# Performance work log

Measured on AMD Instinct MI355X. Metric: run time of the kernel, lower is better.

## Reference

```python
import math
import jax, jax.numpy as jnp
from jax import lax

D_MODEL = 1024
BATCH = 8
SEQ = 2048
DEPTH = 4
DEC_BATCH = 128
DEC_SEQ = 8

N_EVEN = (DEPTH + 1) // 2
N_ODD = DEPTH // 2
CONV_W = 4
NORM_EPS = 1e-6
RWKV_HEADS = 8
RWKV_HD = 64
RWKV_W = RWKV_HEADS * RWKV_HD
DECAY_LORA = 64
AAA_LORA = 64
GATE_LORA = 128
RWKV_PROJ = 3 * RWKV_W + DECAY_LORA + AAA_LORA + GATE_LORA
RWKV_GN_EPS = 64e-5
GDN_HEADS = 4
GDN_HD = 128
GDN_W = GDN_HEADS * GDN_HD
GDN_QKV = 3 * GDN_W
GDN_PROJ = GDN_QKV + GDN_W + 2 * GDN_HEADS
GDN_CHUNK = 64
EVEN_PROJ = RWKV_PROJ + GDN_PROJ
MIX_W = RWKV_W + GDN_W
LRU_W = D_MODEL
LRU_HEADS = 8
LRU_BW = LRU_W // LRU_HEADS
LRU_C = 8.0
D_FF = 4 * D_MODEL


def rmsnorm(x, w, eps=NORM_EPS):
    xf = x.astype(jnp.float32)
    y = xf * lax.rsqrt(jnp.mean(xf * xf, -1, keepdims=True) + eps)
    return (y * w.astype(jnp.float32)).astype(x.dtype)


def l2norm(x, eps=1e-6):
    xf = x.astype(jnp.float32)
    return xf * lax.rsqrt(jnp.sum(xf * xf, -1, keepdims=True) + eps)


def causal_conv(x, buf, w):
    T = x.shape[1]
    xp = jnp.concatenate([buf.astype(x.dtype), x], axis=1)
    y = sum(w[j] * xp[:, j:j + T] for j in range(CONV_W))
    return y, xp[:, T:]


def wkv7_scan(r, w, k, v, a, b, S0):
    def step(S, inp):
        r_t, w_t, k_t, v_t, a_t, b_t = inp
        sa = jnp.einsum('bhvk,bhk->bhv', S, a_t)
        S = S * w_t[:, :, None, :] + sa[..., None] * b_t[:, :, None, :] + v_t[..., None] * k_t[:, :, None, :]
        return S, jnp.einsum('bhvk,bhk->bhv', S, r_t)
    xs = tuple(jnp.swapaxes(t, 0, 1) for t in (r, w, k, v, a, b))
    S, y = lax.scan(step, S0, xs)
    return jnp.swapaxes(y, 0, 1), S


def rwkv7_mix(p, prev, mu, w0, w2, a0, a2, g2, k_k, k_a, r_k, ln_w, ln_b, S0):
    B, T, _ = p.shape
    f32 = jnp.float32
    shifted = jnp.concatenate([prev[:, None].astype(p.dtype), p[:, :-1]], axis=1)
    xs = p + mu * (shifted - p)
    o1, o2, o3 = RWKV_W, 2 * RWKV_W, 3 * RWKV_W
    o4 = o3 + DECAY_LORA
    o5 = o4 + AAA_LORA
    r, k, v = xs[..., :o1], xs[..., o1:o2], xs[..., o2:o3]
    xw, xa, xg = xs[..., o3:o4], xs[..., o4:o5], xs[..., o5:]
    w_log = -jax.nn.softplus(-(w0 + jnp.tanh(xw) @ w2).astype(f32)) - 0.5
    decay = jnp.exp(-jnp.exp(w_log))
    a = jax.nn.sigmoid((a0 + xa @ a2).astype(f32))
    g = jax.nn.sigmoid(xg) @ g2
    heads = lambda t: t.astype(f32).reshape(B, T, RWKV_HEADS, RWKV_HD)
    hk = lambda t: t.astype(f32).reshape(RWKV_HEADS, RWKV_HD)
    r, k, v, decay, a = heads(r), heads(k), heads(v), heads(decay), heads(a)
    kk = l2norm(k * hk(k_k))
    k = k * (1.0 + (a - 1.0) * hk(k_a))
    y, S = wkv7_scan(r, decay, k, v, -kk, kk * a, S0.astype(f32))
    mean = jnp.mean(y, -1, keepdims=True)
    var = jnp.mean(jnp.square(y - mean), -1, keepdims=True)
    y = (y - mean) * lax.rsqrt(var + RWKV_GN_EPS) * hk(ln_w) + hk(ln_b)
    y = y + jnp.sum(r * k * r_k.astype(f32), -1, keepdims=True) * v
    out = y.reshape(B, T, RWKV_W).astype(p.dtype) * g
    return out, S, p[:, -1]


def gated_delta_chunked(q, k, v, g, beta, S0):
    B, T, H, _ = q.shape
    C = min(GDN_CHUNK, T)
    pad = (-T) % C
    N = (T + pad) // C

    def chunks(t):
        t = jnp.pad(t, [(0, 0), (0, pad)] + [(0, 0)] * (t.ndim - 2))
        t = t.reshape((B, N, C) + t.shape[2:])
        perm = (1, 0, 3, 2, 4) if t.ndim == 5 else (1, 0, 3, 2)
        return t.transpose(perm)

    q, k, v, g, beta = chunks(q), chunks(k), chunks(v), chunks(g), chunks(beta)
    gc = jnp.cumsum(g, axis=-1)
    kb = k * beta[..., None]
    vb = v * beta[..., None]
    idx = jnp.arange(C)
    incl = idx[:, None] >= idx[None, :]
    strict = idx[:, None] > idx[None, :]
    diff = gc[..., :, None] - gc[..., None, :]
    decay = jnp.where(incl, jnp.exp(jnp.where(incl, diff, 0.0)), 0.0)
    L = jnp.where(strict, jnp.einsum('nbhid,nbhjd->nbhij', kb, k) * decay, 0.0)
    eye = jnp.broadcast_to(jnp.eye(C, dtype=L.dtype), L.shape)
    Tinv = lax.linalg.triangular_solve(eye + L, eye, left_side=True, lower=True, unit_diagonal=True)
    u = jnp.einsum('nbhij,nbhjd->nbhid', Tinv, vb)
    w = jnp.einsum('nbhij,nbhjd->nbhid', Tinv, kb * jnp.exp(gc)[..., None])
    qk = jnp.where(incl, jnp.einsum('nbhid,nbhjd->nbhij', q, k) * decay, 0.0)

    def step(S, inp):
        q_c, k_c, u_c, w_c, qk_c, gc_c = inp
        v_new = u_c - jnp.einsum('bhck,bhkv->bhcv', w_c, S)
        o = jnp.einsum('bhck,bhkv->bhcv', q_c * jnp.exp(gc_c)[..., None], S) + jnp.einsum('bhij,bhjv->bhiv', qk_c, v_new)
        g_last = gc_c[..., -1:]
        S = S * jnp.exp(g_last)[..., None] + jnp.einsum('bhck,bhcv->bhkv', k_c * jnp.exp(g_last - gc_c)[..., None], v_new)
        return S, o

    S, o = lax.scan(step, S0, (q, k, u, w, qk, gc))
    o = o.transpose(1, 0, 3, 2, 4).reshape(B, N * C, H, -1)[:, :T]
    return o, S


def gdn_mix(p, buf, conv_w, A_log, dt_bias, norm_w, S0):
    B, T, _ = p.shape
    f32 = jnp.float32
    qkv, new_buf = causal_conv(p[..., :GDN_QKV], buf, conv_w)
    qkv = jax.nn.silu(qkv)
    z = p[..., GDN_QKV:GDN_QKV + GDN_W]
    b_raw = p[..., GDN_QKV + GDN_W:GDN_QKV + GDN_W + GDN_HEADS]
    a_raw = p[..., GDN_QKV + GDN_W + GDN_HEADS:]
    heads = lambda t: t.reshape(B, T, GDN_HEADS, GDN_HD)
    q = l2norm(heads(qkv[..., :GDN_W])) * (GDN_HD ** -0.5)
    k = l2norm(heads(qkv[..., GDN_W:2 * GDN_W]))
    v = heads(qkv[..., 2 * GDN_W:]).astype(f32)
    beta = jax.nn.sigmoid(b_raw.astype(f32))
    g = -jnp.exp(A_log.astype(f32)) * jax.nn.softplus(a_raw.astype(f32) + dt_bias.astype(f32))
    o, S = gated_delta_chunked(q, k, v, g, beta, S0.astype(f32))
    o = o * lax.rsqrt(jnp.mean(o * o, -1, keepdims=True) + NORM_EPS) * norm_w.astype(f32)
    o = o * jax.nn.silu(heads(z).astype(f32))
    return o.reshape(B, T, GDN_W).astype(p.dtype), S, new_buf


def lru_mix(xn, w_in, conv_w, conv_b, wa, ba, wi, bi, L, h0, buf):
    B, T, _ = xn.shape
    f32 = jnp.float32
    proj = xn @ w_in
    gate_branch, xb = proj[..., :LRU_W], proj[..., LRU_W:]
    xc, new_buf = causal_conv(xb, buf, conv_w)
    xc = xc + conv_b
    xh = xc.reshape(B, T, LRU_HEADS, LRU_BW)
    r = jax.nn.sigmoid((jnp.einsum('bthi,hij->bthj', xh, wa) + ba).astype(f32))
    i = jax.nn.sigmoid((jnp.einsum('bthi,hij->bthj', xh, wi) + bi).astype(f32))
    log_a = -LRU_C * r * jax.nn.softplus(-L.astype(f32))
    mult = jnp.sqrt(-jnp.expm1(2.0 * log_a))
    a = jnp.exp(log_a).reshape(B, T, LRU_W)
    bvals = (mult * i * xh.astype(f32)).reshape(B, T, LRU_W)
    bvals = bvals.at[:, 0].add(a[:, 0] * h0.astype(f32))

    def comb(c1, c2):
        a1, b1 = c1
        a2, b2 = c2
        return a1 * a2, a2 * b1 + b2

    _, h = lax.associative_scan(comb, (a, bvals), axis=1)
    y = h.astype(xn.dtype) * jax.nn.gelu(gate_branch, approximate=True)
    return y, h[:, -1], new_buf


def sq_relu_mlp(x, up, down):
    return jnp.square(jax.nn.relu(x @ up)) @ down


def setup_inputs(seed: int = 0) -> dict:
    key = jax.random.key(seed)
    ks = jax.random.split(key, 48)
    f32 = jnp.float32

    def nrm(i, shape, scale):
        return jax.random.normal(ks[i], shape, f32) * scale

    def uni(i, shape, lo, hi):
        return jax.random.uniform(ks[i], shape, f32, lo, hi)

    dt = jnp.exp(uni(26, (N_EVEN, GDN_HEADS), math.log(1e-3), math.log(1e-1)))
    a_base = uni(36, (N_ODD, LRU_HEADS, LRU_BW), 0.9, 0.999)
    s = a_base ** (1.0 / LRU_C)
    return {
        'x_prompt': nrm(0, (BATCH, SEQ, D_MODEL), 1.0),
        'x_sample': nrm(1, (DEC_BATCH, DEC_SEQ, D_MODEL), 1.0),
        'state_rwkv': nrm(2, (N_EVEN, DEC_BATCH, RWKV_HEADS, RWKV_HD, RWKV_HD), 0.3),
        'state_rwkv_shift': nrm(3, (N_EVEN, DEC_BATCH, RWKV_PROJ), 1.0),
        'state_gdn': nrm(4, (N_EVEN, DEC_BATCH, GDN_HEADS, GDN_HD, GDN_HD), 0.3),
        'state_gdn_conv': nrm(5, (N_EVEN, DEC_BATCH, CONV_W - 1, GDN_QKV), 1.0),
        'state_lru': nrm(6, (N_ODD, DEC_BATCH, LRU_W), 0.5),
        'state_lru_conv': nrm(7, (N_ODD, DEC_BATCH, CONV_W - 1, LRU_W), 1.0),
        'norm_mix': 1.0 + nrm(8, (DEPTH, D_MODEL), 0.02),
        'norm_mlp': 1.0 + nrm(9, (DEPTH, D_MODEL), 0.02),
        'norm_final': 1.0 + nrm(10, (D_MODEL,), 0.02),
        'w_in_even': nrm(11, (N_EVEN, D_MODEL, EVEN_PROJ), D_MODEL ** -0.5),
        'w_out_even': nrm(12, (N_EVEN, MIX_W, D_MODEL), MIX_W ** -0.5),
        'rwkv_mu': uni(13, (N_EVEN, RWKV_PROJ), 0.0, 1.0),
        'rwkv_w0': uni(14, (N_EVEN, RWKV_W), -6.0, 0.0),
        'rwkv_w2': nrm(15, (N_EVEN, DECAY_LORA, RWKV_W), 0.5 * DECAY_LORA ** -0.5),
        'rwkv_a0': nrm(16, (N_EVEN, RWKV_W), 0.1),
        'rwkv_a2': nrm(17, (N_EVEN, AAA_LORA, RWKV_W), 0.5 * AAA_LORA ** -0.5),
        'rwkv_g2': nrm(18, (N_EVEN, GATE_LORA, RWKV_W), GATE_LORA ** -0.5),
        'rwkv_k_k': 0.85 + nrm(19, (N_EVEN, RWKV_W), 0.05),
        'rwkv_k_a': 1.0 + nrm(20, (N_EVEN, RWKV_W), 0.05),
        'rwkv_r_k': nrm(21, (N_EVEN, RWKV_HEADS, RWKV_HD), 0.1),
        'rwkv_ln_w': 1.0 + nrm(22, (N_EVEN, RWKV_W), 0.02),
        'rwkv_ln_b': nrm(23, (N_EVEN, RWKV_W), 0.02),
        'gdn_conv_w': nrm(24, (N_EVEN, CONV_W, GDN_QKV), CONV_W ** -0.5),
        'gdn_A_log': jnp.log(uni(25, (N_EVEN, GDN_HEADS), 1.0, 16.0)),
        'gdn_dt_bias': dt + jnp.log(-jnp.expm1(-dt)),
        'gdn_norm_w': 1.0 + nrm(27, (N_EVEN, GDN_HD), 0.02),
        'w_in_odd': nrm(28, (N_ODD, D_MODEL, 2 * LRU_W), D_MODEL ** -0.5),
        'w_out_odd': nrm(29, (N_ODD, LRU_W, D_MODEL), LRU_W ** -0.5),
        'lru_conv_w': nrm(30, (N_ODD, CONV_W, LRU_W), CONV_W ** -0.5),
        'lru_conv_b': nrm(31, (N_ODD, LRU_W), 0.02),
# ... rest of the reference not shown
```

## Files before the change

kernel.hip:

```cpp
#include <hip/hip_runtime.h>
#include <hip/hip_cooperative_groups.h>
#include <cstdio>
#include <cstdint>
namespace cg = cooperative_groups;
#define DUPMASK 0ull
#define EXTRA_SYNCS 0
namespace pg8 {
#define PG8_LAS __attribute__((address_space(3)))
typedef unsigned short bf16_t;
typedef short bf16x8 __attribute__((ext_vector_type(8)));
typedef float f32x4 __attribute__((ext_vector_type(4)));
typedef unsigned u32x4 __attribute__((ext_vector_type(4)));
constexpr int BM = 256, BK = 64, HALF = 128, HTB = HALF * BK * 2  , STAGE_BYTES = 8 * HTB, NXCD = 8, WGM = 8;

__host__ __device__ __forceinline__ int lds_byte(int r, int c) { const int st = (r >> 4) * 2 + (c >> 5), rr = r & 15, cc = c & 31, ob = rr * 64 + cc * 2; return st * 1024 + (ob ^ (((ob >> 9) & 1) << 5)); }
__host__ __device__ __forceinline__ void stage_rc(int b, int& R, int& C) { const int st = b / 1024, sb = b % 1024, swz = sb ^ (((sb >> 9) & 1) << 5); R = (st >> 1) * 16 + swz / 64; C = (st & 1) * 32 + (swz % 64) / 2; }
__host__ __device__ __forceinline__ int perm32(int rho) { const int n = rho >> 4, i = rho & 15; return 8 * (i >> 2) + 4 * n + (i & 3); }

struct Unit { int pm, pn, kofs, nt, atomic; };
struct Gemm { const bf16_t* A; const bf16_t* Bt; int M, N, K; };

struct StaticOrder {
    int nM, nN, nwg, G, c, ntK;
    __host__ __device__ void init(int M, int N, int G_, int c_, int K_) { nM = M / BM; nN = N / BM; nwg = nM * nN; G = G_; c = c_; ntK = K_ / BK; }
// ... 581 lines not shown
        }
        asm volatile("" ::: "memory");
        {
            bf16x8 ax[4];
#pragma unroll
            for (int ks = 0; ks < 4; ++ks) ax[ks] = *(const LAS bf16x8*)(LIN + fr * RP_LINS + 128 + ks * 32 + fq * 8);
#pragma unroll
            for (int nt = 0; nt < 4; ++nt) { const int n = h * 64 + fr * 4 + nt;
                bf16x8 Bg[4];
#pragma unroll
                for (int ks = 0; ks < 4; ++ks) Bg[ks] = *(const bf16x8*)(G2T + n * 128 + ks * 32 + fq * 8);
                pg8::f32x4 z = {0.f, 0.f, 0.f, 0.f};
                ag[nt] = __builtin_amdgcn_mfma_f32_16x16x32_bf16(ax[0], Bg[0], z, 0, 0, 0);
#pragma unroll
                for (int ks = 1; ks < 4; ++ks) ag[nt] = __builtin_amdgcn_mfma_f32_16x16x32_bf16(ax[ks], Bg[ks], ag[nt], 0, 0, 0);
            }
        }
        asm volatile("" ::: "memory");
        const int c0 = h * 64 + fr * 4;
#define LD4(dst, p) do { const v2u w_ = *(const LAS v2u*)(p); dst[0] = bflo(w_.x); dst[1] = bfhi(w_.x); dst[2] = bflo(w_.y); dst[3] = bfhi(w_.y); } while (0)
#define LDF4(dst, p) do { const f32x4 w_ = *(const LAS f32x4*)(p); dst[0] = w_.x; dst[1] = w_.y; dst[2] = w_.z; dst[3] = w_.w; } while (0)
#pragma unroll
        for (int j = 0; j < 4; ++j) {
            const int tk = fq * 4 + j; const size_t m = (size_t)(m0 + tk);
            const bool sfirst = !prompt && ((tk & 7) == 0);
            float r4[4], k4[4], v4[4], pr[4], pk[4], pv[4], cm[4];
            LD4(r4, TILE + (tk + 1) * RPROJ + c0); LD4(k4, TILE + (tk + 1) * RPROJ + 512 + c0); LD4(v4, TILE + (tk + 1) * RPROJ + 1024 + c0);
            if (sfirst) { LDF4(pr, SH + (tk >> 3) * RPROJ + c0); LDF4(pk, SH + (tk >> 3) * RPROJ + 512 + c0); LDF4(pv, SH + (tk >> 3) * RPROJ + 1024 + c0); }
            else { LD4(pr, TILE + tk * RPROJ + c0); LD4(pk, TILE + tk * RPROJ + 512 + c0); LD4(pv, TILE + tk * RPROJ + 1024 + c0); }
            float xr[4], xk[4], xv[4], av[4], k2[4], krw[4]; float ssq = 0.f;
            LDF4(cm, CST + c0);
#pragma unroll
            for (int nt = 0; nt < 4; ++nt) xr[nt] = r4[nt] + cm[nt] * (pr[nt] - r4[nt]);
            LDF4(cm, CST + 512 + c0);
#pragma unroll
            for (int nt = 0; nt < 4; ++nt) xk[nt] = k4[nt] + cm[nt] * (pk[nt] - k4[nt]);
            LDF4(cm, CST + 1024 + c0);
#pragma unroll
            for (int nt = 0; nt < 4; ++nt) xv[nt] = v4[nt] + cm[nt] * (pv[nt] - v4[nt]);
            LDF4(cm, CST + 2560 + c0);
#pragma unroll
            for (int nt = 0; nt < 4; ++nt) { krw[nt] = xk[nt] * cm[nt]; ssq += krw[nt] * krw[nt]; }
            LDF4(cm, CST + 2048 + c0);
#pragma unroll
            for (int nt = 0; nt < 4; ++nt) av[nt] = sigmoidf_(cm[nt] + aa[nt][j]);
            LDF4(cm, CST + 3072 + c0);
#pragma unroll
            for (int nt = 0; nt < 4; ++nt) k2[nt] = xk[nt] * (1.0f + (av[nt] - 1.0f) * cm[nt]);
            ssq = allsum16(ssq);
            const float rn = rsqrtf(ssq + 1e-6f);
            float br = 0.f, kr = 0.f, rk = 0.f, w0v[4], rkv[4];
            LDF4(w0v, CST + 1536 + c0); LDF4(rkv, CST + 3584 + c0);
            float ou[4], oa[4], ob[4], ok[4], ow[4], og[4];
#pragma unroll
            for (int nt = 0; nt < 4; ++nt) {
                const float kk = krw[nt] * rn, bb = kk * av[nt], r = xr[nt];
                const float ew = 0.6065306597126334f * sigmoidf_(w0v[nt] + aw[nt][j]); const float dec = __expf(-ew);
                ob[nt] = bf2f((bf16)f2bf(bb)); ok[nt] = bf2f((bf16)f2bf(k2[nt]));
                br += ob[nt] * r; kr += ok[nt] * r; rk += r * k2[nt] * rkv[nt];
                ou[nt] = 1.0f - dec; oa[nt] = -kk; ow[nt] = dec * r; og[nt] = ag[nt][j]; }
            const size_t o = m * RW + c0;
#define ST4(ARR, f) do { v2u w_; w_.x = pk2(f[0], f[1]); w_.y = pk2(f[2], f[3]); *(v2u*)(ARR + o) = w_; } while (0)
            ST4(RU, ou); ST4(RA, oa); ST4(RB, ob); ST4(RK, ok); ST4(RWR, ow); ST4(RV, xv); ST4(RG, og);
#undef ST4
            br = allsum16(br); kr = allsum16(kr); rk = allsum16(rk);
            if (fr == 0) *(f32x4*)(RSC + (m * 8 + h) * 4) = (f32x4){br, kr, rk, 0.f};
        }
#undef LD4
#undef LDF4
        if (prompt) { if ((m0 & (TP - 1)) == TP - 16) { float* o = C.out + O_SH_P + ((size_t)i * NB + (m0 >> 11)) * RPROJ; for (int cc = tid; cc < RPROJ; cc += NTHR) o[cc] = bf2f(TILE[16 * RPROJ + cc]); } }
        else { float* o = C.out + O_SH_S + ((size_t)i * SB + sb) * RPROJ; for (int cc = tid; cc < 2 * RPROJ; cc += NTHR) { const int s = cc >= RPROJ ? 1 : 0; o[cc] = bf2f(TILE[(8 + 8 * s) * RPROJ + (cc - s * RPROJ)]); } }
        __syncthreads();
    }
}

__device__ __forceinline__ void unpack8(v4u c, float (&f)[8]) { f[0] = bflo(c.x); f[1] = bfhi(c.x); f[2] = bflo(c.y); f[3] = bfhi(c.y); f[4] = bflo(c.z); f[5] = bfhi(c.z); f[6] = bflo(c.w); f[7] = bfhi(c.w); }
__device__ __forceinline__ v4u pack8(const float (&f)[8]) { v4u o; o.x = pk2(f[0], f[1]); o.y = pk2(f[2], f[3]); o.z = pk2(f[4], f[5]); o.w = pk2(f[6], f[7]); return o; }
__device__ __forceinline__ void phase_gdn_prep(Ctx& C, int i) {
    PHASE_IDS
    LAS float* cwl = (LAS float*)C.lds;
    const bf16* PG = (const bf16*)(C.ws + WS_PROJ);
    bf16* GQ = (bf16*)(C.ws + WS_GQ); bf16* GK = (bf16*)(C.ws + WS_GK); bf16* GV = (bf16*)(C.ws + WS_GV); bf16* GZ = (bf16*)(C.ws + WS_GZ);
    float* GSC = (float*)(C.ws + WS_GSC); const float* P8 = (const float*)(C.ws + WS_P8);
    const float* cw = C.in[24] + (size_t)i * 4 * GQKV; const float* A_log = C.in[25] + i * GH; const float* dtb = C.in[26] + i * GH;
    for (int e = tid; e < 4 * GQKV; e += NTHR) cwl[e] = cw[e];
    __syncthreads();
    for (int tile = C.bid; tile < M / 8; tile += C.G) {
        const int m = tile * 8 + wave; const bool prompt = m < MP;
        const int t = prompt ? (m & (TP - 1)) : ((m - MP) & 7); const int b = prompt ? (m >> 11) : ((m - MP) >> 3);
        const bool last = prompt ? (t == TP - 1) : (t == 7);
        const bf16* P = PG + (size_t)m * GPR;
        const float* cs = C.in[5] + ((size_t)i * SB + (prompt ? 0 : b)) * 3 * GQKV;
        float* go = prompt ? C.out + O_GC_P + ((size_t)i * NB + b) * 3 * GQKV : C.out + O_GC_S + ((size_t)i * SB + b) * 3 * GQKV;
        float val[3][8];
#pragma unroll
        for (int blk = 0; blk < 3; ++blk) {
            const int col0 = blk * 512 + lane * 8;
            float xr[4][8];
            unpack8(*(const v4u*)(P + col0), xr[0]);
#pragma unroll
            for (int j = 1; j < 4; ++j) {
                if (t - j >= 0) unpack8(*(const v4u*)(P - (size_t)j * GPR + col0), xr[j]);
                else if (prompt) {
#pragma unroll
                    for (int e = 0; e < 8; ++e) xr[j][e] = 0.f; }
                else { const f32x4 a = *(const f32x4*)(cs + (3 + t - j) * GQKV + col0), c4 = *(const f32x4*)(cs + (3 + t - j) * GQKV + col0 + 4);
                    xr[j][0] = a.x; xr[j][1] = a.y; xr[j][2] = a.z; xr[j][3] = a.w; xr[j][4] = c4.x; xr[j][5] = c4.y; xr[j][6] = c4.z; xr[j][7] = c4.w; }
            }
#pragma unroll
            for (int h4 = 0; h4 < 2; ++h4) {
                const f32x4 w0 = *(const LAS f32x4*)(cwl + col0 + h4 * 4), w1 = *(const LAS f32x4*)(cwl + GQKV + col0 + h4 * 4), w2 = *(const LAS f32x4*)(cwl + 2 * GQKV + col0 + h4 * 4), w3 = *(const LAS f32x4*)(cwl + 3 * GQKV + col0 + h4 * 4);
#pragma unroll
                for (int e = 0; e < 4; ++e) { const int ee = h4 * 4 + e; val[blk][ee] = siluf_(w0[e] * xr[3][ee] + w1[e] * xr[2][ee] + w2[e] * xr[1][ee] + w3[e] * xr[0][ee]); }
            }
            if (last) {
#pragma unroll
                for (int j = 0; j < 3; ++j) { *(f32x4*)(go + j * GQKV + col0) = (f32x4){xr[2 - j][0], xr[2 - j][1], xr[2 - j][2], xr[2 - j][3]}; *(f32x4*)(go + j * GQKV + col0 + 4) = (f32x4){xr[2 - j][4], xr[2 - j][5], xr[2 - j][6], xr[2 - j][7]}; }
            }
        }
        float sq = 0.f, sk = 0.f;
#pragma unroll
        for (int e = 0; e < 8; ++e) { sq += val[0][e] * val[0][e]; sk += val[1][e] * val[1][e]; }
        sq = allsum16(sq); sk = allsum16(sk);
        const float nq = rsqrtf(sq + 1e-6f) * 0.08838834764831845f, nk = rsqrtf(sk + 1e-6f);
        float qh[8], kh[8];
#pragma unroll
        for (int e = 0; e < 8; ++e) { qh[e] = val[0][e] * nq; kh[e] = val[1][e] * nk; }
        const v4u qp = pack8(qh), kp = pack8(kh);
        const size_t o = (size_t)m * GW + lane * 8;
        *(v4u*)(GQ + o) = qp; *(v4u*)(GK + o) = kp; *(v4u*)(GV + o) = pack8(val[2]);
        float qr[8], kr[8]; unpack8(qp, qr); unpack8(kp, kr);
        float qk = 0.f;
#pragma unroll
        for (int e = 0; e < 8; ++e) qk += qr[e] * kr[e];
        qk = allsum16(qk);
        float z[8]; unpack8(*(const v4u*)(P + GQKV + lane * 8), z);
#pragma unroll
        for (int e = 0; e < 8; ++e) z[e] = siluf_(z[e]);
        *(v4u*)(GZ + o) = pack8(z);
        if ((lane & 15) == 0) { const int hh = lane >> 4;
            const float braw = P8[(size_t)m * 8 + hh], araw = P8[(size_t)m * 8 + 4 + hh];
            const float g = -__expf(A_log[hh]) * softplusf_(araw + dtb[hh]);
            *(f32x4*)(GSC + ((size_t)m * 4 + hh) * 4) = (f32x4){__expf(g), sigmoidf_(braw), qk, 0.f}; }
    }
}

__device__ __forceinline__ void bf8_to_lds(LAS float* dst, v4u c) {
    *(LAS f32x4*)dst = (f32x4){bflo(c.x), bfhi(c.x), bflo(c.y), bfhi(c.y)};
    *(LAS f32x4*)(dst + 4) = (f32x4){bflo(c.z), bfhi(c.z), bflo(c.w), bfhi(c.w)};
}

__device__ __forceinline__ f32x2 fma2(f32x2 a, f32x2 b, f32x2 c) { return __builtin_elementwise_fma(a, b, c); }
constexpr int SCAN_UNR = 4;
constexpr int GVS = 132, GVEC = 16 * 2 * GVS;
struct ROps { f32x4 u, a, b, k, w; float v; f32x2 sc; };
__device__ __forceinline__ ROps r_ld(const LAS float* B, int t, int kq, int vidx) {
    ROps o; const LAS float* V = B + t * 320 + kq * 4;
    o.u = *(const LAS f32x4*)V; o.a = *(const LAS f32x4*)(V + 64); o.b = *(const LAS f32x4*)(V + 128); o.k = *(const LAS f32x4*)(V + 192); o.w = *(const LAS f32x4*)(V + 256);
    o.v = B[5120 + t * 16 + vidx]; o.sc = *(const LAS f32x2*)(B + 5376 + t * 2); return o;
}
template <int TB> __device__ __forceinline__ void rwkv_block(f32x4& S, const LAS float* B, int kq, int vidx, float* yo) {
    f32x2 S0 = {S.x, S.y}, S1 = {S.z, S.w}; float ykeep = 0.f;
    ROps c = r_ld(B, 0, kq, vidx);
#pragma unroll 1
    for (int t0 = 0; t0 < TB; t0 += SCAN_UNR)
#pragma unroll
    for (int tt = 0; tt < SCAN_UNR; ++tt) {
        const int t = t0 + tt;
        ROps n = r_ld(B, (t + 1) & 15, kq, vidx);
        const f32x2 a0 = {c.a.x, c.a.y}, a1 = {c.a.z, c.a.w}, w0 = {c.w.x, c.w.y}, w1 = {c.w.z, c.w.w};
        const f32x2 ps = fma2(S1, a1, S0 * a0), py = fma2(S1, w1, S0 * w0);
        const float sa = allsum16(ps.x + ps.y), yp = allsum16(py.x + py.y);
        const f32x2 u0 = {c.u.x, c.u.y}, u1 = {c.u.z, c.u.w}, b0 = {c.b.x, c.b.y}, b1 = {c.b.z, c.b.w}, k0 = {c.k.x, c.k.y}, k1 = {c.k.z, c.k.w};
        const f32x2 sa2 = {sa, sa}, v2 = {c.v, c.v};
        S0 = fma2(-u0, S0, S0); S1 = fma2(-u1, S1, S1);
        S0 = fma2(sa2, b0, S0); S1 = fma2(sa2, b1, S1);
        S0 = fma2(v2, k0, S0); S1 = fma2(v2, k1, S1);
        const float y = yp + sa * c.sc.x + c.v * c.sc.y;
        ykeep = (kq == t) ? y : ykeep;
        c = n;
    }
    if (TB == 16 || kq < TB) yo[(size_t)kq * RW] = ykeep;
    S = (f32x4){S0.x, S0.y, S1.x, S1.y};
}
struct GOps { f32x4 q0, q1, k0, k1; float v; f32x4 sc; };
__device__ __forceinline__ GOps g_ld(const LAS float* B, int t, int kq, int vidx) {
    GOps o; const LAS float* V = B + t * 256 + kq * 8;
    o.q0 = *(const LAS f32x4*)V; o.q1 = *(const LAS f32x4*)(V + 4); o.k0 = *(const LAS f32x4*)(V + 128); o.k1 = *(const LAS f32x4*)(V + 132);
    o.v = B[4096 + t * 16 + vidx]; o.sc = *(const LAS f32x4*)(B + 4352 + t * 4); return o;
}
template <int TB> __device__ __forceinline__ void gdn_block(f32x2 (&S)[4], const LAS float* B, int kq, int vidx, float* oo) {
    float okeep = 0.f;
    GOps c = g_ld(B, 0, kq, vidx);
#pragma unroll 1
    for (int t0 = 0; t0 < TB; t0 += SCAN_UNR)
#pragma unroll
    for (int tt = 0; tt < SCAN_UNR; ++tt) {
        const int t = t0 + tt;
        GOps n = g_ld(B, (t + 1) & 15, kq, vidx);
        const f32x2 k[4] = {{c.k0.x, c.k0.y}, {c.k0.z, c.k0.w}, {c.k1.x, c.k1.y}, {c.k1.z, c.k1.w}}, q[4] = {{c.q0.x, c.q0.y}, {c.q0.z, c.q0.w}, {c.q1.x, c.q1.y}, {c.q1.z, c.q1.w}};
        const f32x2 pk = fma2(S[3], k[3], fma2(S[2], k[2], fma2(S[1], k[1], S[0] * k[0]))), pq = fma2(S[3], q[3], fma2(S[2], q[2], fma2(S[1], q[1], S[0] * q[0])));
        const float kts = allsum16(pk.x + pk.y), qts = allsum16(pq.x + pq.y);
        const float alpha = c.sc.x, beta = c.sc.y, qk = c.sc.z;
        const float coef = beta * (c.v - alpha * kts);
        const f32x2 al2 = {alpha, alpha}, cf2 = {coef, coef};
#pragma unroll
        for (int e = 0; e < 4; ++e) S[e] = fma2(al2, S[e], k[e] * cf2);
        const float o = alpha * qts + qk * coef;
        okeep = (kq == t) ? o : okeep;
        c = n;
    }
    if (TB == 16 || kq < TB) oo[(size_t)kq * GW] = okeep;
}
__device__ __forceinline__ float sum8(float x) { x += dppf<0x141>(x); x += dppf<0x4E>(x); x += dppf<0xB1>(x); return x; }
struct ROps8 { f32x4 u[2], a[2], b[2], k[2], w[2]; float v; f32x2 sc; };
__device__ __forceinline__ ROps8 r_ld8(const LAS float* B, int t, int kq, int vidx) {
    ROps8 o; const LAS float* V = B + t * 320 + kq * 8;
#pragma unroll
    for (int h = 0; h < 2; ++h) { o.u[h] = *(const LAS f32x4*)(V + 4 * h); o.a[h] = *(const LAS f32x4*)(V + 64 + 4 * h); o.b[h] = *(const LAS f32x4*)(V + 128 + 4 * h); o.k[h] = *(const LAS f32x4*)(V + 192 + 4 * h); o.w[h] = *(const LAS f32x4*)(V + 256 + 4 * h); }
    o.v = B[5120 + t * 16 + vidx]; o.sc = *(const LAS f32x2*)(B + 5376 + t * 2); return o;
}
#define PAIRS(V_) {{V_[0].x, V_[0].y}, {V_[0].z, V_[0].w}, {V_[1].x, V_[1].y}, {V_[1].z, V_[1].w}}
template <int TB> __device__ __forceinline__ void rwkv_block8(f32x2 (&S)[4], const LAS float* B, int kq, int vidx, float* yo) {
    float ykA = 0.f, ykB = 0.f;
    ROps8 c = r_ld8(B, 0, kq, vidx);
#pragma unroll 1
    for (int t0 = 0; t0 < TB; t0 += SCAN_UNR)
#pragma unroll
    for (int tt = 0; tt < SCAN_UNR; ++tt) {
        const int t = t0 + tt;
        const ROps8 n = r_ld8(B, (t + 1) & 15, kq, vidx);
        const f32x2 a[4] = PAIRS(c.a), w[4] = PAIRS(c.w), u[4] = PAIRS(c.u), b[4] = PAIRS(c.b), k[4] = PAIRS(c.k);
        const f32x2 ps = fma2(S[3], a[3], fma2(S[2], a[2], fma2(S[1], a[1], S[0] * a[0]))), py = fma2(S[3], w[3], fma2(S[2], w[2], fma2(S[1], w[1], S[0] * w[0])));
        const float sa = sum8(ps.x + ps.y), yp = sum8(py.x + py.y);
        const f32x2 sa2 = {sa, sa}, v2 = {c.v, c.v};
#pragma unroll
        for (int e = 0; e < 4; ++e) { S[e] = fma2(-u[e], S[e], S[e]); S[e] = fma2(sa2, b[e], S[e]); S[e] = fma2(v2, k[e], S[e]); }
        const float y = yp + sa * c.sc.x + c.v * c.sc.y;
        ykA = (kq == t) ? y : ykA; ykB = (kq + 8 == t) ? y : ykB;
        c = n;
    }
    yo[(size_t)kq * RW] = ykA;
    if (TB == 16) yo[(size_t)(kq + 8) * RW] = ykB;
}
struct GOps8 { f32x4 q[4], k[4]; float v; f32x4 sc; };
__device__ __forceinline__ GOps8 g_ld8(const LAS float* B, int t, int kq, int vidx) {
    GOps8 o; const LAS float* V = B + t * (2 * GVS) + kq * 16 + (kq >> 2) * 4;
#pragma unroll
    for (int h = 0; h < 4; ++h) { o.q[h] = *(const LAS f32x4*)(V + 4 * h); o.k[h] = *(const LAS f32x4*)(V + GVS + 4 * h); }
    o.v = B[GVEC + t * 16 + vidx]; o.sc = *(const LAS f32x4*)(B + GVEC + 256 + t * 4); return o;
}
#define PAIRS8(V_) {{V_[0].x, V_[0].y}, {V_[0].z, V_[0].w}, {V_[1].x, V_[1].y}, {V_[1].z, V_[1].w}, {V_[2].x, V_[2].y}, {V_[2].z, V_[2].w}, {V_[3].x, V_[3].y}, {V_[3].z, V_[3].w}}
template <int TB> __device__ __forceinline__ void gdn_block8(f32x2 (&S)[8], const LAS float* B, int kq, int vidx, float* oo) {
    float okA = 0.f, okB = 0.f;
    GOps8 c = g_ld8(B, 0, kq, vidx);
#pragma unroll 1
    for (int t0 = 0; t0 < TB; t0 += SCAN_UNR)
#pragma unroll
    for (int tt = 0; tt < SCAN_UNR; ++tt) {
        const int t = t0 + tt;
        const GOps8 n = g_ld8(B, (t + 1) & 15, kq, vidx);
        const f32x2 k[8] = PAIRS8(c.k), q[8] = PAIRS8(c.q);
        f32x2 pk = S[0] * k[0], pq = S[0] * q[0];
#pragma unroll
        for (int e = 1; e < 8; ++e) { pk = fma2(S[e], k[e], pk); pq = fma2(S[e], q[e], pq); }
        const float kts = sum8(pk.x + pk.y), qts = sum8(pq.x + pq.y);
        const float alpha = c.sc.x, beta = c.sc.y, qk = c.sc.z;
        const float coef = beta * (c.v - alpha * kts);
        const f32x2 al2 = {alpha, alpha}, cf2 = {coef, coef};
#pragma unroll
        for (int e = 0; e < 8; ++e) S[e] = fma2(al2, S[e], k[e] * cf2);
        const float o = alpha * qts + qk * coef;
        okA = (kq == t) ? o : okA; okB = (kq + 8 == t) ? o : okB;
        c = n;
    }
    oo[(size_t)kq * GW] = okA;
    if (TB == 16) oo[(size_t)(kq + 8) * GW] = okB;
}
constexpr int SC_NBLK = 128 + 16;
constexpr int RBUF = 16 * 5 * 64 + 16 * 16 + 16 * 2;
constexpr int GBUF = GVEC + 16 * 16 + 16 * 4;
__device__ __forceinline__ void phase_scan(Ctx& C, int i) {
    PHASE_IDS
    const int w = wave & 1; const bool cw = (wave < 2) || (wave >= 6);
    int sub = lane >> 3, kq = lane & 7, ht = tid & 255;
#define RELAUNDER do { int tl_ = tid; asm volatile("" : "+v"(tl_)); ht = tl_ & 255; sub = (tl_ & 63) >> 3; kq = tl_ & 7; } while (0)
    LAS float* const ldsf = (LAS float*)C.lds;
    if (wave < 4) {
        LAS float* const buf0 = ldsf;
        const unsigned char* SCN = C.ws + WS_SCN; const bf16* RV = (const bf16*)(C.ws + WS_RV); const float* RSC = (const float*)(C.ws + WS_RSC);
        float* YRAW = (float*)(C.ws + WS_YRAW);
        v4u st[3]; v4u stv; f32x2 sts; f32x4 Snext = {0.f, 0.f, 0.f, 0.f}, Snext1 = {0.f, 0.f, 0.f, 0.f};
#define R_DESC(blk, m0, tb, head, quarter, b, isprompt) \
        size_t m0; int tb, head, quarter, b; bool isprompt; \
        if ((blk) < 128) { isprompt = true; const int seq = C.bid >> 5; b = seq; head = (C.bid >> 2) & 7; quarter = C.bid & 3; m0 = (size_t)seq * TP + (size_t)(blk) * 16; tb = 16; } \
        else { isprompt = false; const int su = C.bid * 16 + ((blk) - 128); b = su >> 5; head = (su >> 2) & 7; quarter = su & 3; m0 = (size_t)MP + (size_t)b * TS; tb = 8; }
#define R_STAGE_LOAD(blk) do { R_DESC(blk, m0_, tb_, head_, quarter_, b_, ip_) \
        _Pragma("unroll") for (int q = 0; q < 3; ++q) { const int id = ht + 256 * q; const int tok = id / 40, rem = id - tok * 40, vec = rem >> 3, part = rem & 7; \
            if (id < 640 && tok < tb_) st[q] = *(const v4u*)(SCN + (size_t)vec * A17 + ((m0_ + tok) * RW + head_ * 64 + part * 8) * 2); } \
        if (ht < 32) { const int tok = ht >> 1; if (tok < tb_) stv = *(const v4u*)(RV + (m0_ + tok) * RW + head_ * 64 + quarter_ * 16 + (ht & 1) * 8); } \
        else if (ht < 48) { const int tok = ht - 32; if (tok < tb_) sts = *(const f32x2*)(RSC + ((m0_ + tok) * 8 + head_) * 4); } \
        if (!ip_ && cw) { const float* s0_ = C.in[2] + ((size_t)(i * SB + b_) * RH + head_) * 4096 + (quarter_ * 16 + w * 8 + sub) * 64 + kq * 8; Snext = *(const f32x4*)s0_; Snext1 = *(const f32x4*)(s0_ + 4); } else { Snext = (f32x4){0.f, 0.f, 0.f, 0.f}; Snext1 = Snext; } } while (0)
#define R_STAGE_WRITE(blk) do { LAS float* B = buf0 + ((blk) & 1) * RBUF; \
        _Pragma("unroll") for (int q = 0; q < 3; ++q) { const int id = ht + 256 * q; const int tok = id / 40, rem = id - tok * 40, vec = rem >> 3, part = rem & 7; \
            if (id < 640) bf8_to_lds(B + (tok * 5 + vec) * 64 + part * 8, st[q]); } \
        if (ht < 32) bf8_to_lds(B + 5120 + (ht >> 1) * 16 + (ht & 1) * 8, stv); \
        else if (ht < 48) *(LAS f32x2*)(B + 5376 + (ht - 32) * 2) = sts; } while (0)
        R_STAGE_LOAD(0);
        f32x2 S[4] = {{Snext.x, Snext.y}, {Snext.z, Snext.w}, {Snext1.x, Snext1.y}, {Snext1.z, Snext1.w}};
        R_STAGE_WRITE(0);
        __syncthreads();
#pragma unroll 1
        for (int blk = 0; blk < SC_NBLK; ++blk) {
            RELAUNDER;
            R_DESC(blk, m0, tb, head, quarter, b, isprompt)
            const bool last = isprompt ? (blk == 127) : true;
            if (blk + 1 < SC_NBLK) R_STAGE_LOAD(blk + 1);
            const LAS float* B = buf0 + (blk & 1) * RBUF;
            const int row = quarter * 16 + w * 8 + sub;
            float* yo = YRAW + m0 * RW + head * 64 + row;
            if (cw) {
            if (tb == 16) rwkv_block8<16>(S, B, kq, w * 8 + sub, yo); else rwkv_block8<8>(S, B, kq, w * 8 + sub, yo);
            if (last) {
                float* So = (isprompt ? C.out + O_RWKV_P + ((size_t)(i * NB + b) * RH + head) * 4096 : C.out + O_RWKV_S + ((size_t)(i * SB + b) * RH + head) * 4096);
                *(f32x4*)(So + row * 64 + kq * 8) = (f32x4){S[0].x, S[0].y, S[1].x, S[1].y}; *(f32x4*)(So + row * 64 + kq * 8 + 4) = (f32x4){S[2].x, S[2].y, S[3].x, S[3].y};
                S[0] = (f32x2){Snext.x, Snext.y}; S[1] = (f32x2){Snext.z, Snext.w}; S[2] = (f32x2){Snext1.x, Snext1.y}; S[3] = (f32x2){Snext1.z, Snext1.w};
            }
            }
            if (blk + 1 < SC_NBLK) R_STAGE_WRITE(blk + 1);
            __syncthreads();
        }
#undef R_DESC
#undef R_STAGE_LOAD
#undef R_STAGE_WRITE
    } else {
        LAS float* const buf0 = ldsf + 2 * RBUF;
        const bf16* GQ = (const bf16*)(C.ws + WS_GQ); const bf16* GV = (const bf16*)(C.ws + WS_GV); const float* GSC = (const float*)(C.ws + WS_GSC);
        float* ORAW = (float*)(C.ws + WS_ORAW);
        v4u st[2]; v4u stv; f32x4 sts; float Snext[16];
#pragma unroll
        for (int e = 0; e < 16; ++e) Snext[e] = 0.f;
#define G_DESC(blk, m0, tb, head, cgp, b, isprompt) \
        size_t m0; int tb, head, cgp, b; bool isprompt; \
        if ((blk) < 128) { isprompt = true; const int seq = C.bid >> 5; b = seq; head = (C.bid >> 3) & 3; cgp = C.bid & 7; m0 = (size_t)seq * TP + (size_t)(blk) * 16; tb = 16; } \
        else { isprompt = false; const int su = C.bid * 16 + ((blk) - 128); b = su >> 5; head = (su >> 3) & 3; cgp = su & 7; m0 = (size_t)MP + (size_t)b * TS; tb = 8; }
#define G_STAGE_LOAD(blk) do { G_DESC(blk, m0_, tb_, head_, cgp_, b_, ip_) \
        _Pragma("unroll") for (int q = 0; q < 2; ++q) { const int id = ht + 256 * q; const int tok = id >> 5, vec = (id >> 4) & 1, part = id & 15; \
            if (tok < tb_) st[q] = *(const v4u*)(GQ + (size_t)vec * (A17 / 2) + (m0_ + tok) * GW + head_ * 128 + part * 8); } \
        if (ht < 32) { const int tok = ht >> 1; if (tok < tb_) stv = *(const v4u*)(GV + (m0_ + tok) * GW + head_ * 128 + cgp_ * 16 + (ht & 1) * 8); } \
        else if (ht < 48) { const int tok = ht - 32; if (tok < tb_) sts = *(const f32x4*)(GSC + ((m0_ + tok) * 4 + head_) * 4); } \
        if (!ip_ && cw) { const float* S0 = C.in[4] + ((size_t)(i * SB + b_) * GH + head_) * 16384 + cgp_ * 16 + w * 8 + sub; \
            _Pragma("unroll") for (int e = 0; e < 16; ++e) Snext[e] = S0[(size_t)(kq * 16 + e) * 128]; } \
        else { _Pragma("unroll") for (int e = 0; e < 16; ++e) Snext[e] = 0.f; } } while (0)
#define G_STAGE_WRITE(blk) do { LAS float* B = buf0 + ((blk) & 1) * GBUF; \
        _Pragma("unroll") for (int q = 0; q < 2; ++q) { const int id = ht + 256 * q; const int tok = id >> 5, vec = (id >> 4) & 1, part = id & 15; \
            bf8_to_lds(B + (tok * 2 + vec) * GVS + part * 8 + (part >> 3) * 4, st[q]); } \
        if (ht < 32) bf8_to_lds(B + GVEC + (ht >> 1) * 16 + (ht & 1) * 8, stv); \
        else if (ht < 48) *(LAS f32x4*)(B + GVEC + 256 + (ht - 32) * 4) = sts; } while (0)
        G_STAGE_LOAD(0);
        f32x2 S[8];
#pragma unroll
        for (int e = 0; e < 8; ++e) S[e] = (f32x2){Snext[2 * e], Snext[2 * e + 1]};
        G_STAGE_WRITE(0);
        __syncthreads();
#pragma unroll 1
        for (int blk = 0; blk < SC_NBLK; ++blk) {
            RELAUNDER;
            G_DESC(blk, m0, tb, head, cgp, b, isprompt)
            const bool last = isprompt ? (blk == 127) : true;
            if (blk + 1 < SC_NBLK) G_STAGE_LOAD(blk + 1);
            const LAS float* B = buf0 + (blk & 1) * GBUF;
            const int col = cgp * 16 + w * 8 + sub;
            float* oo = ORAW + m0 * GW + head * 128 + col;
            if (cw) {
            if (tb == 16) gdn_block8<16>(S, B, kq, w * 8 + sub, oo); else gdn_block8<8>(S, B, kq, w * 8 + sub, oo);
            if (last) {
                float* So = (isprompt ? C.out + O_GDN_P + ((size_t)(i * NB + b) * GH + head) * 16384 : C.out + O_GDN_S + ((size_t)(i * SB + b) * GH + head) * 16384) + col;
#pragma unroll
                for (int e = 0; e < 8; ++e) { So[(size_t)(kq * 16 + 2 * e) * 128] = S[e].x; So[(size_t)(kq * 16 + 2 * e + 1) * 128] = S[e].y; S[e] = (f32x2){Snext[2 * e], Snext[2 * e + 1]}; }
            }
            }
            if (blk + 1 < SC_NBLK) G_STAGE_WRITE(blk + 1);
            __syncthreads();
        }
#undef G_DESC
#undef G_STAGE_LOAD
#undef G_STAGE_WRITE
    }
}

__device__ __forceinline__ void phase_post(Ctx& C, int i) {
    PHASE_IDS
    const int gw = C.bid * NWAVES + wave, NGW = C.G * NWAVES;
    const float* YRAW = (const float*)(C.ws + WS_YRAW); const float* ORAW = (const float*)(C.ws + WS_ORAW);
    const bf16* RV = (const bf16*)(C.ws + WS_RV); const bf16* RG = (const bf16*)(C.ws + WS_RG); const float* RSC = (const float*)(C.ws + WS_RSC); const bf16* GZ = (const bf16*)(C.ws + WS_GZ);
    bf16* YM = (bf16*)(C.ws + WS_XN);
    const float* lnwp = C.in[22] + i * RW + lane * 8; const float* lnbp = C.in[23] + i * RW + lane * 8; const float* gnwp = C.in[27] + i * GHD + (lane & 15) * 8;
    float lnw[8], lnb[8], gnw[8];
#pragma unroll
    for (int e = 0; e < 8; ++e) { lnw[e] = lnwp[e]; lnb[e] = lnbp[e]; gnw[e] = gnwp[e]; }
    for (int m = gw; m < M; m += NGW) {
        const size_t mm = (size_t)m;
        const f32x4 y0 = *(const f32x4*)(YRAW + mm * RW + lane * 8), y1 = *(const f32x4*)(YRAW + mm * RW + lane * 8 + 4);
        const f32x4 o0 = *(const f32x4*)(ORAW + mm * GW + lane * 8), o1 = *(const f32x4*)(ORAW + mm * GW + lane * 8 + 4);
        const v4u vv = *(const v4u*)(RV + mm * RW + lane * 8), gg = *(const v4u*)(RG + mm * RW + lane * 8), zz = *(const v4u*)(GZ + mm * GW + lane * 8);
        const float rk = RSC[(mm * 8 + (lane >> 3)) * 4 + 2];
        float y[8] = {y0.x, y0.y, y0.z, y0.w, y1.x, y1.y, y1.z, y1.w}, v[8], g[8], o[8];
        unpack8(vv, v); unpack8(gg, g);
        float s = ((y[0] + y[1]) + (y[2] + y[3])) + ((y[4] + y[5]) + (y[6] + y[7]));
        const float mean = sum8(s) * (1.f / 64.f); float q = 0.f;
#pragma unroll
        for (int e = 0; e < 8; ++e) { y[e] -= mean; q += y[e] * y[e]; }
        const float rstd = rsqrtf(sum8(q) * (1.f / 64.f) + 64e-5f);
#pragma unroll
        for (int e = 0; e < 8; ++e) o[e] = (y[e] * rstd * lnw[e] + lnb[e] + rk * v[e]) * g[e];
        *(v4u*)(YM + mm * D + lane * 8) = pack8(o);
        float z[8]; unpack8(zz, z);
        float x[8] = {o0.x, o0.y, o0.z, o0.w, o1.x, o1.y, o1.z, o1.w}; float q2 = 0.f;
#pragma unroll
        for (int e = 0; e < 8; ++e) q2 += x[e] * x[e];
        const float rs = rsqrtf(allsum16(q2) * (1.f / 128.f) + 1e-6f);
#pragma unroll
        for (int e = 0; e < 8; ++e) o[e] = x[e] * rs * gnw[e] * z[e];
        *(v4u*)(YM + mm * D + 512 + lane * 8) = pack8(o);
    }
}

constexpr int XS = 1032;
__device__ __forceinline__ void phase_lru_prep(Ctx& C, int i) {
    PHASE_IDS
    LAS bf16* xc = (LAS bf16*)C.lds;
    const bf16* PO = (const bf16*)(C.ws + WS_PROJ);
    bf16* LP = (bf16*)(C.ws + WS_LP); bf16* LH = (bf16*)(C.ws + WS_LH); float* LT = (float*)(C.ws + WS_LTOT);
    const bf16* WA = (const bf16*)(C.ws + WS_WA) + wave * 16384; const bf16* WI = (const bf16*)(C.ws + WS_WI) + wave * 16384;
    const float* cw = C.in[30] + (size_t)i * 4 * D; const float* cb = C.in[31] + i * D;
    const float* ba = C.in[33] + i * D; const float* bi = C.in[35] + i * D; const float* Lp = C.in[36] + i * D;
    const int fr = lane & 15, fq = lane >> 4, h = wave;
    LAS float* CSTL = (LAS float*)(C.lds + 67584);
    for (int c = tid; c < D; c += NTHR) { CSTL[c] = ba[c]; CSTL[D + c] = bi[c]; CSTL[2 * D + c] = softplusf_(-Lp[c]); }
    for (int tile = C.bid; tile < M / 32; tile += C.G) {
        const int m0 = tile * 32; const bool prompt = m0 < MP;
        const bf16* P = PO + (size_t)m0 * 2048;
        bf16x8 Bc[4][2];
#pragma unroll
        for (int ks = 0; ks < 4; ++ks) { Bc[ks][0] = *(const bf16x8*)(WA + fr * 128 + ks * 32 + fq * 8); Bc[ks][1] = *(const bf16x8*)(WI + fr * 128 + ks * 32 + fq * 8); }
        {
            const int rg = tid >> 7;
            const bool seqstart = prompt ? (((m0 & (TP - 1)) == 0) && rg == 0) : true;
#pragma unroll 1
            for (int hh = 0; hh < 2; ++hh) {
                const int c0 = (tid & 127) * 8 + hh * 4;
                float xr[11][4];
#pragma unroll
                for (int r = 0; r < 11; ++r) { const int tr = rg * 8 - 3 + r;
                    if (r >= 3 || !seqstart) { const v2u w = *(const v2u*)(P + (ptrdiff_t)tr * 2048 + 1024 + c0); xr[r][0] = bflo(w.x); xr[r][1] = bfhi(w.x); xr[r][2] = bflo(w.y); xr[r][3] = bfhi(w.y); }
                    else if (prompt) { xr[r][0] = 0.f; xr[r][1] = 0.f; xr[r][2] = 0.f; xr[r][3] = 0.f; }
                    else { const f32x4 a = *(const f32x4*)(C.in[7] + ((size_t)i * SB + ((m0 - MP) >> 3) + rg) * 3 * D + r * D + c0); xr[r][0] = a.x; xr[r][1] = a.y; xr[r][2] = a.z; xr[r][3] = a.w; } }
                const f32x4 t0 = *(const f32x4*)(cw + c0), t1 = *(const f32x4*)(cw + D + c0), t2 = *(const f32x4*)(cw + 2 * D + c0), t3 = *(const f32x4*)(cw + 3 * D + c0), bs = *(const f32x4*)(cb + c0);
#pragma unroll
                for (int t8 = 0; t8 < 8; ++t8) { float y[4];
#pragma unroll
                    for (int e = 0; e < 4; ++e) y[e] = t0[e] * xr[t8][e] + t1[e] * xr[t8 + 1][e] + t2[e] * xr[t8 + 2][e] + t3[e] * xr[t8 + 3][e] + bs[e];
                    v2u o; o.x = pk2(y[0], y[1]); o.y = pk2(y[2], y[3]);
                    *(LAS v2u*)(xc + (rg * 8 + t8) * XS + c0) = o; }
            }
        }
        __syncthreads();
#pragma unroll
        for (int nt = 0; nt < 8; ++nt) {
            pg8::f32x4 aa[2] = {{0.f, 0.f, 0.f, 0.f}, {0.f, 0.f, 0.f, 0.f}}, ai[2] = {{0.f, 0.f, 0.f, 0.f}, {0.f, 0.f, 0.f, 0.f}};
            bf16x8 Bn[4][2];
            if (nt + 1 < 8) {
#pragma unroll
                for (int ks = 0; ks < 4; ++ks) { Bn[ks][0] = *(const bf16x8*)(WA + ((nt + 1) * 16 + fr) * 128 + ks * 32 + fq * 8); Bn[ks][1] = *(const bf16x8*)(WI + ((nt + 1) * 16 + fr) * 128 + ks * 32 + fq * 8); } }
#pragma unroll
            for (int ks = 0; ks < 4; ++ks) {
                const bf16x8 bfa = Bc[ks][0], bfi = Bc[ks][1];
#pragma unroll
                for (int mt = 0; mt < 2; ++mt) { const bf16x8 af = *(const LAS bf16x8*)(xc + (mt * 16 + fr) * XS + h * 128 + ks * 32 + fq * 8);
                    aa[mt] = __builtin_amdgcn_mfma_f32_16x16x32_bf16(af, bfa, aa[mt], 0, 0, 0); ai[mt] = __builtin_amdgcn_mfma_f32_16x16x32_bf16(af, bfi, ai[mt], 0, 0, 0); }
            }
            const int ch = h * 128 + nt * 16 + fr;
            const float bac = CSTL[ch], bic = CSTL[D + ch], spl = CSTL[2 * D + ch];
            float IA[2][4], IB[2][4], GA[2], GB[2], EA[2], EB[2];
#pragma unroll
            for (int mt = 0; mt < 2; ++mt) {
                float pa = 1.f, pb = 0.f;
#pragma unroll
                for (int j = 0; j < 4; ++j) {
                    const int tok = mt * 16 + fq * 4 + j; const float xv = bf2f(xc[tok * XS + ch]);
                    const float r = sigmoidf_(aa[mt][j] + bac), ig = sigmoidf_(ai[mt][j] + bic);
                    const float la = -8.0f * r * spl; const float A = __expf(la); const float x2 = 2.0f * la;
                    const float om_s = -x2 * (1.0f + x2 * (0.5f + x2 * (0.16666667f + x2 * (0.041666668f + x2 * 0.008333334f))));
                    const float om = (x2 > -0.25f) ? om_s : (1.0f - A * A); const float mult = __builtin_amdgcn_sqrtf(fmaxf(om, 0.f)); const float B = mult * ig * xv;
                    pb = A * pb + B; pa = pa * A; IA[mt][j] = pa; IB[mt][j] = pb;
                }
                float ga = pa, gb = pb;
                { const float qa = __shfl_up(ga, 16), qb = __shfl_up(gb, 16); const bool doit = prompt ? (fq >= 1) : ((fq & 1) != 0); if (doit) { gb = ga * qb + gb; ga = qa * ga; } }
                { const float qa = __shfl_up(ga, 32), qb = __shfl_up(gb, 32); if (prompt && fq >= 2) { gb = ga * qb + gb; ga = qa * ga; } }
                GA[mt] = ga; GB[mt] = gb;
                { const float qa = __shfl_up(ga, 16), qb = __shfl_up(gb, 16); const bool doit = prompt ? (fq >= 1) : ((fq & 1) != 0); EA[mt] = doit ? qa : 1.f; EB[mt] = doit ? qb : 0.f; }
            }
            { const float ta = __shfl(GA[0], fr + 48), tb = __shfl(GB[0], fr + 48); if (prompt) { EB[1] = EA[1] * tb + EB[1]; EA[1] = ta * EA[1]; } }
#pragma unroll
            for (int mt = 0; mt < 2; ++mt)
#pragma unroll
                for (int j = 0; j < 4; ++j) { const size_t m = (size_t)(m0 + mt * 16 + fq * 4 + j);
                    const float Pv = EA[mt] * IA[mt][j], Hv = IA[mt][j] * EB[mt] + IB[mt][j];
                    LP[m * D + ch] = (bf16)f2bf(Pv); LH[m * D + ch] = (bf16)f2bf(Hv);
                    if (mt == 1 && j == 3 && fq == 3) *(f32x2*)(LT + ((size_t)tile * D + ch) * 2) = (f32x2){Pv, Hv}; }
            if (nt + 1 < 8) {
// ... 208 lines not shown
```

Measured before the change: 3.820 ms.

## Move scan staging loads to non-compute waves and drop GDN LDS padding

The RWKV and GDN scan phases now give all global-to-LDS staging of the next token block to the non-compute waves (cw false), each using 128 threads with more vector loads per thread. Before, every wave including the compute waves shared the staging work. The compute waves should then spend their time only on the recurrence and overlap better with the prefetch. The GDN LDS layout also drops its padded row stride (132 and the extra 4-float gap) for a dense 128 stride, which shrinks the buffer but may bring back LDS bank conflicts on the compute-side reads.

```diff
diff --git a/kernel.hip b/kernel.hip
--- a/kernel.hip
+++ b/kernel.hip
@@ -757,7 +757,6 @@
 
 __device__ __forceinline__ f32x2 fma2(f32x2 a, f32x2 b, f32x2 c) { return __builtin_elementwise_fma(a, b, c); }
 constexpr int SCAN_UNR = 4;
-constexpr int GVS = 132, GVEC = 16 * 2 * GVS;
 struct ROps { f32x4 u, a, b, k, w; float v; f32x2 sc; };
 __device__ __forceinline__ ROps r_ld(const LAS float* B, int t, int kq, int vidx) {
     ROps o; const LAS float* V = B + t * 320 + kq * 4;
@@ -850,10 +849,10 @@
 }
 struct GOps8 { f32x4 q[4], k[4]; float v; f32x4 sc; };
 __device__ __forceinline__ GOps8 g_ld8(const LAS float* B, int t, int kq, int vidx) {
-    GOps8 o; const LAS float* V = B + t * (2 * GVS) + kq * 16 + (kq >> 2) * 4;
-#pragma unroll
-    for (int h = 0; h < 4; ++h) { o.q[h] = *(const LAS f32x4*)(V + 4 * h); o.k[h] = *(const LAS f32x4*)(V + GVS + 4 * h); }
-    o.v = B[GVEC + t * 16 + vidx]; o.sc = *(const LAS f32x4*)(B + GVEC + 256 + t * 4); return o;
+    GOps8 o; const LAS float* V = B + t * 256 + kq * 16;
+#pragma unroll
+    for (int h = 0; h < 4; ++h) { o.q[h] = *(const LAS f32x4*)(V + 4 * h); o.k[h] = *(const LAS f32x4*)(V + 128 + 4 * h); }
+    o.v = B[4096 + t * 16 + vidx]; o.sc = *(const LAS f32x4*)(B + 4352 + t * 4); return o;
 }
 #define PAIRS8(V_) {{V_[0].x, V_[0].y}, {V_[0].z, V_[0].w}, {V_[1].x, V_[1].y}, {V_[1].z, V_[1].w}, {V_[2].x, V_[2].y}, {V_[2].z, V_[2].w}, {V_[3].x, V_[3].y}, {V_[3].z, V_[3].w}}
 template <int TB> __device__ __forceinline__ void gdn_block8(f32x2 (&S)[8], const LAS float* B, int kq, int vidx, float* oo) {
@@ -884,7 +883,7 @@
 }
 constexpr int SC_NBLK = 128 + 16;
 constexpr int RBUF = 16 * 5 * 64 + 16 * 16 + 16 * 2;
-constexpr int GBUF = GVEC + 16 * 16 + 16 * 4;
+constexpr int GBUF = 16 * 2 * 128 + 16 * 16 + 16 * 4;
 __device__ __forceinline__ void phase_scan(Ctx& C, int i) {
     PHASE_IDS
     const int w = wave & 1; const bool cw = (wave < 2) || (wave >= 6);
@@ -895,22 +894,24 @@
         LAS float* const buf0 = ldsf;
         const unsigned char* SCN = C.ws + WS_SCN; const bf16* RV = (const bf16*)(C.ws + WS_RV); const float* RSC = (const float*)(C.ws + WS_RSC);
         float* YRAW = (float*)(C.ws + WS_YRAW);
-        v4u st[3]; v4u stv; f32x2 sts; f32x4 Snext = {0.f, 0.f, 0.f, 0.f}, Snext1 = {0.f, 0.f, 0.f, 0.f};
+        v4u st[5]; v4u stv; f32x2 sts; f32x4 Snext = {0.f, 0.f, 0.f, 0.f}, Snext1 = {0.f, 0.f, 0.f, 0.f};
 #define R_DESC(blk, m0, tb, head, quarter, b, isprompt) \
         size_t m0; int tb, head, quarter, b; bool isprompt; \
         if ((blk) < 128) { isprompt = true; const int seq = C.bid >> 5; b = seq; head = (C.bid >> 2) & 7; quarter = C.bid & 3; m0 = (size_t)seq * TP + (size_t)(blk) * 16; tb = 16; } \
         else { isprompt = false; const int su = C.bid * 16 + ((blk) - 128); b = su >> 5; head = (su >> 2) & 7; quarter = su & 3; m0 = (size_t)MP + (size_t)b * TS; tb = 8; }
 #define R_STAGE_LOAD(blk) do { R_DESC(blk, m0_, tb_, head_, quarter_, b_, ip_) \
-        _Pragma("unroll") for (int q = 0; q < 3; ++q) { const int id = ht + 256 * q; const int tok = id / 40, rem = id - tok * 40, vec = rem >> 3, part = rem & 7; \
-            if (id < 640 && tok < tb_) st[q] = *(const v4u*)(SCN + (size_t)vec * A17 + ((m0_ + tok) * RW + head_ * 64 + part * 8) * 2); } \
-        if (ht < 32) { const int tok = ht >> 1; if (tok < tb_) stv = *(const v4u*)(RV + (m0_ + tok) * RW + head_ * 64 + quarter_ * 16 + (ht & 1) * 8); } \
-        else if (ht < 48) { const int tok = ht - 32; if (tok < tb_) sts = *(const f32x2*)(RSC + ((m0_ + tok) * 8 + head_) * 4); } \
+        if (!cw) { const int hx = ht & 127; \
+        _Pragma("unroll") for (int q = 0; q < 5; ++q) { const int id = hx + 128 * q; const int tok = id / 40, rem = id - tok * 40, vec = rem >> 3, part = rem & 7; \
+            if (tok < tb_) st[q] = *(const v4u*)(SCN + (size_t)vec * A17 + ((m0_ + tok) * RW + head_ * 64 + part * 8) * 2); } \
+        if (hx < 32) { const int tok = hx >> 1; if (tok < tb_) stv = *(const v4u*)(RV + (m0_ + tok) * RW + head_ * 64 + quarter_ * 16 + (hx & 1) * 8); } \
+        else if (hx < 48) { const int tok = hx - 32; if (tok < tb_) sts = *(const f32x2*)(RSC + ((m0_ + tok) * 8 + head_) * 4); } } \
         if (!ip_ && cw) { const float* s0_ = C.in[2] + ((size_t)(i * SB + b_) * RH + head_) * 4096 + (quarter_ * 16 + w * 8 + sub) * 64 + kq * 8; Snext = *(const f32x4*)s0_; Snext1 = *(const f32x4*)(s0_ + 4); } else { Snext = (f32x4){0.f, 0.f, 0.f, 0.f}; Snext1 = Snext; } } while (0)
 #define R_STAGE_WRITE(blk) do { LAS float* B = buf0 + ((blk) & 1) * RBUF; \
-        _Pragma("unroll") for (int q = 0; q < 3; ++q) { const int id = ht + 256 * q; const int tok = id / 40, rem = id - tok * 40, vec = rem >> 3, part = rem & 7; \
-            if (id < 640) bf8_to_lds(B + (tok * 5 + vec) * 64 + part * 8, st[q]); } \
-        if (ht < 32) bf8_to_lds(B + 5120 + (ht >> 1) * 16 + (ht & 1) * 8, stv); \
-        else if (ht < 48) *(LAS f32x2*)(B + 5376 + (ht - 32) * 2) = sts; } while (0)
+        if (!cw) { const int hx = ht & 127; \
+        _Pragma("unroll") for (int q = 0; q < 5; ++q) { const int id = hx + 128 * q; const int tok = id / 40, rem = id - tok * 40, vec = rem >> 3, part = rem & 7; \
+            bf8_to_lds(B + (tok * 5 + vec) * 64 + part * 8, st[q]); } \
+        if (hx < 32) bf8_to_lds(B + 5120 + (hx >> 1) * 16 + (hx & 1) * 8, stv); \
+        else if (hx < 48) *(LAS f32x2*)(B + 5376 + (hx - 32) * 2) = sts; } } while (0)
         R_STAGE_LOAD(0);
         f32x2 S[4] = {{Snext.x, Snext.y}, {Snext.z, Snext.w}, {Snext1.x, Snext1.y}, {Snext1.z, Snext1.w}};
         R_STAGE_WRITE(0);
@@ -942,7 +943,7 @@
         LAS float* const buf0 = ldsf + 2 * RBUF;
         const bf16* GQ = (const bf16*)(C.ws + WS_GQ); const bf16* GV = (const bf16*)(C.ws + WS_GV); const float* GSC = (const float*)(C.ws + WS_GSC);
         float* ORAW = (float*)(C.ws + WS_ORAW);
-        v4u st[2]; v4u stv; f32x4 sts; float Snext[16];
+        v4u st[4]; v4u stv; f32x4 sts; float Snext[16];
 #pragma unroll
         for (int e = 0; e < 16; ++e) Snext[e] = 0.f;
 #define G_DESC(blk, m0, tb, head, cgp, b, isprompt) \
@@ -950,18 +951,20 @@
         if ((blk) < 128) { isprompt = true; const int seq = C.bid >> 5; b = seq; head = (C.bid >> 3) & 3; cgp = C.bid & 7; m0 = (size_t)seq * TP + (size_t)(blk) * 16; tb = 16; } \
         else { isprompt = false; const int su = C.bid * 16 + ((blk) - 128); b = su >> 5; head = (su >> 3) & 3; cgp = su & 7; m0 = (size_t)MP + (size_t)b * TS; tb = 8; }
 #define G_STAGE_LOAD(blk) do { G_DESC(blk, m0_, tb_, head_, cgp_, b_, ip_) \
-        _Pragma("unroll") for (int q = 0; q < 2; ++q) { const int id = ht + 256 * q; const int tok = id >> 5, vec = (id >> 4) & 1, part = id & 15; \
+        if (!cw) { const int hx = ht & 127; \
+        _Pragma("unroll") for (int q = 0; q < 4; ++q) { const int id = hx + 128 * q; const int tok = id >> 5, vec = (id >> 4) & 1, part = id & 15; \
             if (tok < tb_) st[q] = *(const v4u*)(GQ + (size_t)vec * (A17 / 2) + (m0_ + tok) * GW + head_ * 128 + part * 8); } \
-        if (ht < 32) { const int tok = ht >> 1; if (tok < tb_) stv = *(const v4u*)(GV + (m0_ + tok) * GW + head_ * 128 + cgp_ * 16 + (ht & 1) * 8); } \
-        else if (ht < 48) { const int tok = ht - 32; if (tok < tb_) sts = *(const f32x4*)(GSC + ((m0_ + tok) * 4 + head_) * 4); } \
+        if (hx < 32) { const int tok = hx >> 1; if (tok < tb_) stv = *(const v4u*)(GV + (m0_ + tok) * GW + head_ * 128 + cgp_ * 16 + (hx & 1) * 8); } \
+        else if (hx < 48) { const int tok = hx - 32; if (tok < tb_) sts = *(const f32x4*)(GSC + ((m0_ + tok) * 4 + head_) * 4); } } \
         if (!ip_ && cw) { const float* S0 = C.in[4] + ((size_t)(i * SB + b_) * GH + head_) * 16384 + cgp_ * 16 + w * 8 + sub; \
             _Pragma("unroll") for (int e = 0; e < 16; ++e) Snext[e] = S0[(size_t)(kq * 16 + e) * 128]; } \
         else { _Pragma("unroll") for (int e = 0; e < 16; ++e) Snext[e] = 0.f; } } while (0)
 #define G_STAGE_WRITE(blk) do { LAS float* B = buf0 + ((blk) & 1) * GBUF; \
-        _Pragma("unroll") for (int q = 0; q < 2; ++q) { const int id = ht + 256 * q; const int tok = id >> 5, vec = (id >> 4) & 1, part = id & 15; \
-            bf8_to_lds(B + (tok * 2 + vec) * GVS + part * 8 + (part >> 3) * 4, st[q]); } \
-        if (ht < 32) bf8_to_lds(B + GVEC + (ht >> 1) * 16 + (ht & 1) * 8, stv); \
-        else if (ht < 48) *(LAS f32x4*)(B + GVEC + 256 + (ht - 32) * 4) = sts; } while (0)
+        if (!cw) { const int hx = ht & 127; \
+        _Pragma("unroll") for (int q = 0; q < 4; ++q) { const int id = hx + 128 * q; const int tok = id >> 5, vec = (id >> 4) & 1, part = id & 15; \
+            bf8_to_lds(B + (tok * 2 + vec) * 128 + part * 8, st[q]); } \
+        if (hx < 32) bf8_to_lds(B + 4096 + (hx >> 1) * 16 + (hx & 1) * 8, stv); \
+        else if (hx < 48) *(LAS f32x4*)(B + 4352 + (hx - 32) * 4) = sts; } } while (0)
         G_STAGE_LOAD(0);
         f32x2 S[8];
 #pragma unroll
```

New measurement: 3.762 ms. About the same (-1.5%).
